# Kernel optimization log

Hardware: AMD Instinct MI355X
Metric: run time of the kernel (lower is better)

## Reference

```python
"""Hybrid diffusion / flow-matching backbone: DEPTH layers of one trunk with two parallel head groups per layer.

Group A is a chunked spatial-gating token MLP (gMLP style); group B is a bidirectional chunked gated linear attention (GLA). Both read the same adaLN-modulated, RMS-normalised input, and their outputs are concatenated into one output projection. The channel mixer is a dense SwiGLU FFN. Sandwich RMSNorm (pre and post) surrounds every sub-layer, and an adaLN gate scales each residual update. Context tokens form an un-noised prefix that runs through the same weights, modulated by c_ctx.

Inputs:
  x      (BATCH, SEQ, D_MODEL)      latent tokens, raster order over a GRID_W-wide grid
  c      (BATCH, D_MODEL)           per-sample conditioning vector
  ctx    (BATCH, CTX_LEN, D_MODEL)  context token sequence
  c_ctx  (D_MODEL,)                 learned conditioning vector for context tokens
  per-layer weights stacked along a leading DEPTH axis
Output: (BATCH, SEQ, D_MODEL) latent stream.
"""
import jax, jax.numpy as jnp
from jax import lax

D_MODEL = 2048
BATCH = 4
SEQ = 4096
DEPTH = 4

GRID_W = 64
CTX_LEN = 256
CHUNK = 128
ROWS_PER_CHUNK = CHUNK // GRID_W
MIX_W = D_MODEL
A_WIDTH = MIX_W // 2
A_HEADS = 8
A_HEAD_DIM = A_WIDTH // A_HEADS
B_WIDTH = MIX_W - A_WIDTH
B_HEADS = 4
B_DV = B_WIDTH // B_HEADS
B_DK = B_DV // 2
B_KEY_W = B_HEADS * B_DK
GATE_RANK = 16
GATE_TAU = 16.0
FFN_HIDDEN = -(-8 * D_MODEL // (3 * 256)) * 256
P_IN = 2 * A_WIDTH + 2 * B_KEY_W + 2 * B_WIDTH + 2 * GATE_RANK
EPS = 1e-6


def rms_norm(x, g):
    xf = x.astype(jnp.float32)
    y = xf * lax.rsqrt(jnp.mean(xf * xf, axis=-1, keepdims=True) + EPS)
    return (y * g.astype(jnp.float32)).astype(x.dtype)


def layer_norm(x, g, b):
    xf = x.astype(jnp.float32)
    mu = jnp.mean(xf, axis=-1, keepdims=True)
    var = jnp.mean(jnp.square(xf - mu), axis=-1, keepdims=True)
    y = (xf - mu) * lax.rsqrt(var + EPS)
    return (y * g.astype(jnp.float32) + b.astype(jnp.float32)).astype(x.dtype)


def modulate(h, shift, scale):
    return h * (1 + scale) + shift


def split_proj(p):
    sizes = (A_WIDTH, A_WIDTH, B_KEY_W, B_KEY_W, B_WIDTH, B_WIDTH, GATE_RANK, GATE_RANK)
    out, start = [], 0
    for s in sizes:
        out.append(p[..., start:start + s])
        start += s
    return out


def spatial_gating(u, v, ln_g, ln_b, w_s, b_s, n_chunks):
    bsz, length, _ = u.shape
    u = jax.nn.gelu(u).reshape(bsz, n_chunks, CHUNK, A_HEADS, A_HEAD_DIM)
    v = jax.nn.gelu(v).reshape(bsz, length, A_HEADS, A_HEAD_DIM)
    v = layer_norm(v, ln_g.reshape(A_HEADS, A_HEAD_DIM), ln_b.reshape(A_HEADS, A_HEAD_DIM))
    v = v.reshape(bsz, n_chunks, CHUNK, A_HEADS, A_HEAD_DIM)
    mixed = jnp.einsum('hij,bnjhd->bnihd', w_s, v) + b_s.T[None, None, :, :, None]
    return (u * mixed).reshape(bsz, length, A_WIDTH)


def gla_prep(q, k, v, d_f, d_b, wd2_f, bd_f, wd2_b, bd_b):
    bsz, length, _ = q.shape
    def heads(t, d):
        return t.astype(jnp.float32).reshape(bsz, length, B_HEADS, d)
    q = heads(q, B_DK) * (B_DK ** -0.5)
    k = heads(k, B_DK)
    v = heads(v, B_DV)
    la_f = heads(jax.nn.log_sigmoid((d_f @ wd2_f + bd_f).astype(jnp.float32)) / GATE_TAU, B_DK)
    la_b = heads(jax.nn.log_sigmoid((d_b @ wd2_b + bd_b).astype(jnp.float32)) / GATE_TAU, B_DK)
    return q, k, v, la_f, la_b


def gla_scan(q, k, v, log_a, s0):
    bsz, length, nh, _ = q.shape
    n = length // CHUNK
    def to_chunks(t):
        return t.reshape(bsz, n, CHUNK, nh, t.shape[-1]).transpose(1, 0, 3, 2, 4)
    tri = jnp.tril(jnp.ones((CHUNK, CHUNK), dtype=bool))[None, None, :, :, None]
    def step(s, inp):
        qc, kc, vc, gc = inp
        b = jnp.cumsum(gc, axis=2)
        b_last = b[:, :, -1:, :]
        rel = jnp.where(tri, b[:, :, :, None, :] - b[:, :, None, :, :], -jnp.inf)
        scores = jnp.einsum('bhid,bhjd,bhijd->bhij', qc, kc, jnp.exp(rel))
        o = jnp.einsum('bhij,bhje->bhie', scores, vc) + jnp.einsum('bhid,bhde->bhie', qc * jnp.exp(b), s)
        s = jnp.exp(b_last[:, :, 0, :, None]) * s + jnp.einsum('bhjd,bhje->bhde', kc * jnp.exp(b_last - b), vc)
        return s, o
    s_fin, o = lax.scan(step, s0, (to_chunks(q), to_chunks(k), to_chunks(v), to_chunks(log_a)))
    o = o.transpose(1, 0, 3, 2, 4).reshape(bsz, length, nh, -1)
    return o, s_fin


def bidir_gla(px, pc):
    qx, kx, vx, fx, bx = px
    qc, kc, vc, fc, bc = pc
    s0 = jnp.zeros((qx.shape[0], B_HEADS, B_DK, B_DV), jnp.float32)
    flip = lambda t: jnp.flip(t, axis=1)
    oc_f, sc_f = gla_scan(qc, kc, vc, fc, s0)
    ox_f, _ = gla_scan(qx, kx, vx, fx, sc_f)
    oc_b, sc_b = gla_scan(flip(qc), flip(kc), flip(vc), flip(bc), s0)
    ox_b, _ = gla_scan(flip(qx), flip(kx), flip(vx), flip(bx), sc_b)
    return ox_f + flip(ox_b), oc_f + flip(oc_b)


def gla_out(o, g, out_g):
    bsz, length = o.shape[:2]
    y = o * lax.rsqrt(jnp.mean(o * o, axis=-1, keepdims=True) + EPS) * out_g.astype(jnp.float32).reshape(B_HEADS, B_DV)
    return y.reshape(bsz, length, B_WIDTH).astype(g.dtype) * jax.nn.silu(g)


def swiglu(h, w_in, w_out):
    a, b = jnp.split(h @ w_in, 2, axis=-1)
    return (jax.nn.silu(a) * b) @ w_out


def trunk_layer(x, xc, c_act, cc_act, w_mod, b_mod, g_pre_mix, g_post_mix, g_pre_ffn, g_post_ffn, w_in, ln_g, ln_b, w_s, b_s, wd2_f, bd_f, wd2_b, bd_b, out_g, w_out, w_ffn_in, w_ffn_out, rows, update_ctx):
    mod_x = jnp.split((c_act @ w_mod + b_mod)[:, None, :], 6, axis=-1)
    mod_c = jnp.split(cc_act @ w_mod + b_mod, 6, axis=-1)
    hx = modulate(rms_norm(x, g_pre_mix), mod_x[0], mod_x[1])
    hc = modulate(rms_norm(xc, g_pre_mix), mod_c[0], mod_c[1])
    ux, vx, qx, kx, vvx, gx, dfx, dbx = split_proj(hx @ w_in)
    uc, vc, qc, kc, vvc, gc, dfc, dbc = split_proj(hc @ w_in)
    gla_x, gla_c = bidir_gla(gla_prep(qx, kx, vvx, dfx, dbx, wd2_f, bd_f, wd2_b, bd_b),
                             gla_prep(qc, kc, vvc, dfc, dbc, wd2_f, bd_f, wd2_b, bd_b))
    a_x = spatial_gating(ux, vx, ln_g, ln_b, w_s, b_s, rows // ROWS_PER_CHUNK)
    y_x = jnp.concatenate([a_x, gla_out(gla_x, gx, out_g)], axis=-1) @ w_out
    x = x + mod_x[2] * rms_norm(y_x, g_post_mix)
    f_x = swiglu(modulate(rms_norm(x, g_pre_ffn), mod_x[3], mod_x[4]), w_ffn_in, w_ffn_out)
    x = x + mod_x[5] * rms_norm(f_x, g_post_ffn)
    if update_ctx:
        a_c = spatial_gating(uc, vc, ln_g, ln_b, w_s, b_s, xc.shape[1] // CHUNK)
        y_c = jnp.concatenate([a_c, gla_out(gla_c, gc, out_g)], axis=-1) @ w_out
        xc = xc + mod_c[2] * rms_norm(y_c, g_post_mix)
        f_c = swiglu(modulate(rms_norm(xc, g_pre_ffn), mod_c[3], mod_c[4]), w_ffn_in, w_ffn_out)
        xc = xc + mod_c[5] * rms_norm(f_c, g_post_ffn)
    return x, xc


def setup_inputs(seed: int = 0) -> dict:
    key = jax.random.key(seed)
    ks = iter(jax.random.split(key, 32))
    f32 = jnp.float32
    def nrm(shape, scale=1.0):
        return jax.random.normal(next(ks), shape, f32) * scale
    def gain(shape):
        return 1.0 + nrm(shape, 0.05)
    L = DEPTH
    return {
        'x': nrm((BATCH, SEQ, D_MODEL)),
        'c': nrm((BATCH, D_MODEL)),
        'ctx': nrm((BATCH, CTX_LEN, D_MODEL)),
        'c_ctx': nrm((D_MODEL,)),
        'w_mod': nrm((L, D_MODEL, 6 * D_MODEL), 0.5 * D_MODEL ** -0.5),
        'b_mod': nrm((L, 6 * D_MODEL), 0.01),
        'g_pre_mix': gain((L, D_MODEL)),
        'g_post_mix': gain((L, D_MODEL)),
        'g_pre_ffn': gain((L, D_MODEL)),
        'g_post_ffn': gain((L, D_MODEL)),
        'w_in': nrm((L, D_MODEL, P_IN), D_MODEL ** -0.5),
        'gmlp_ln_g': gain((L, A_WIDTH)),
        'gmlp_ln_b': nrm((L, A_WIDTH), 0.01),
        'gmlp_ws': nrm((L, A_HEADS, CHUNK, CHUNK), CHUNK ** -0.5),
        'gmlp_bs': gain((L, A_HEADS, CHUNK)),
        'gla_wd2_fwd': nrm((L, GATE_RANK, B_KEY_W), GATE_RANK ** -0.5),
        'gla_bd_fwd': nrm((L, B_KEY_W), 0.1),
        'gla_wd2_bwd': nrm((L, GATE_RANK, B_KEY_W), GATE_RANK ** -0.5),
        'gla_bd_bwd': nrm((L, B_KEY_W), 0.1),
        'gla_out_g': gain((L, B_WIDTH)),
        'w_out': nrm((L, MIX_W, D_MODEL), MIX_W ** -0.5),
        'w_ffn_in': nrm((L, D_MODEL, 2 * FFN_HIDDEN), D_MODEL ** -0.5),
        'w_ffn_out': nrm((L, FFN_HIDDEN, D_MODEL), FFN_HIDDEN ** -0.5),
    }


def reference(x, c, ctx, c_ctx, w_mod, b_mod, g_pre_mix, g_post_mix, g_pre_ffn, g_post_ffn, w_in, gmlp_ln_g, gmlp_ln_b, gmlp_ws, gmlp_bs, gla_wd2_fwd, gla_bd_fwd, gla_wd2_bwd, gla_bd_bwd, gla_out_g, w_out, w_ffn_in, w_ffn_out):
    rows = x.shape[1] // GRID_W
    c_act = jax.nn.silu(c)
    cc_act = jax.nn.silu(c_ctx)
    xc = ctx
    for i in range(DEPTH):
        x, xc = trunk_layer(x, xc, c_act, cc_act, w_mod[i], b_mod[i], g_pre_mix[i], g_post_mix[i], g_pre_ffn[i], g_post_ffn[i], w_in[i], gmlp_ln_g[i], gmlp_ln_b[i], gmlp_ws[i], gmlp_bs[i], gla_wd2_fwd[i], gla_bd_fwd[i], gla_wd2_bwd[i], gla_bd_bwd[i], gla_out_g[i], w_out[i], w_ffn_in[i], w_ffn_out[i], rows, i < DEPTH - 1)
    return x
```

## Files before the change

kernel.hip:

```cpp
#include <hip/hip_runtime.h>
#include <cstdio>
#include <cstdint>
namespace pg8 {
#define PG8_LAS __attribute__((address_space(3)))
typedef unsigned short bf16_t;
typedef short bf16x8 __attribute__((ext_vector_type(8)));
typedef float f32x4 __attribute__((ext_vector_type(4)));
typedef unsigned u32x4 __attribute__((ext_vector_type(4)));
constexpr int BM = 256, BK = 64, HALF = 128, HTB = HALF * BK * 2  , STAGE_BYTES = 8 * HTB, NXCD = 8, WGM = 8;

__host__ __device__ __forceinline__ int lds_byte(int r, int c) { const int st = (r >> 4) * 2 + (c >> 5), rr = r & 15, cc = c & 31, ob = rr * 64 + cc * 2; return st * 1024 + (ob ^ (((ob >> 9) & 1) << 5)); }
__host__ __device__ __forceinline__ void stage_rc(int b, int& R, int& C) { const int st = b / 1024, sb = b % 1024, swz = sb ^ (((sb >> 9) & 1) << 5); R = (st >> 1) * 16 + swz / 64; C = (st & 1) * 32 + (swz % 64) / 2; }
__host__ __device__ __forceinline__ int perm32(int rho) { const int n = rho >> 4, i = rho & 15; return 8 * (i >> 2) + 4 * n + (i & 3); }

struct Unit { int pm, pn, koff, ks; };
struct Gemm { const bf16_t* A; const bf16_t* Bt; int M, N, K, ld; };

struct StaticOrder {
    int nM, nN, nwg, G, c;
    __host__ __device__ void init(int M, int N, int G_, int c_) { nM = M / BM; nN = N / BM; nwg = nM * nN; G = G_; c = c_; }
    __host__ __device__ bool next(int i, Unit& u) const {
        const long L = (long)i * G + c; if (L >= nwg) return false;
        int wgid = (int)L; { const int q = nwg / NXCD, r = nwg % NXCD, xcd = wgid % NXCD, off = wgid / NXCD; wgid = (xcd < r ? xcd * (q + 1) : r * (q + 1) + (xcd - r) * q) + off; }
        const int nig = WGM * nN, gid = wgid / nig, fm = gid * WGM, gsz = (nM - fm) < WGM ? (nM - fm) : WGM;
// ... 317 lines not shown
#pragma unroll 8
        for (int i = 0; i < 32; ++i) { const int kk = 2 * i + (lane >> 5); scr[kk * 33 + (lane & 31)] = __builtin_nontemporal_load(W + (size_t)(k0 + kk) * Nsrc + c0 + (lane & 31)); }
    } else {
#pragma unroll 8
        for (int i = 0; i < 32; ++i) { const int kk = 2 * i + (lane >> 5); scr[kk * 33 + (lane & 31)] = 0.f; }
    }
    LDS_WAIT(); asm volatile("" ::: "memory");
    const int c = lane & 7;
#pragma unroll
    for (int j = 0; j < 4; ++j) { const int n = (lane >> 3) + 8 * j; const LAS float* s = scr + (8 * c) * 33 + n;
        u32x4 o; o.x = pk2(s[0 * 33], s[1 * 33]); o.y = pk2(s[2 * 33], s[3 * 33]); o.z = pk2(s[4 * 33], s[5 * 33]); o.w = pk2(s[6 * 33], s[7 * 33]);
        __builtin_nontemporal_store(o, (u32x4*)(T + (size_t)(n0 + n) * K + k0 + 8 * c)); }
    LDS_WAIT(); asm volatile("" ::: "memory");
}
__device__ __forceinline__ void conv_matrix(const float* W, bf16* T, int K, int Nsrc, int Ndst, int mode, int& it0, int gw, int ngw, LAS float* scr, int lane) {
    const int nblk = Ndst / 32, per_layer = (K / 64) * nblk, total = NL * per_layer;
    int first = ((gw - it0) % ngw + ngw) % ngw;
    for (int it = first; it < total; it += ngw) {
        const int l = it / per_layer, r = it % per_layer, kb = r / nblk, nb = r % nblk;
        transpose_item(W + (size_t)l * K * Nsrc, K, Nsrc, T + (size_t)l * Ndst * K, 32 * nb, map_col(mode, 32 * nb), 64 * kb, scr, lane);
    }
    it0 += total;
}
struct RowArgs { const float* xin_x; const float* xin_c; const float* YP; const bf16* Y; float* X; float* Xw; float* out; bf16* H; const float* modA; const float* modB; const float* gA; const float* gB; int mode; int write_h; int to_out; int pad; };
__device__ __forceinline__ void row_vectors(const RowArgs& a, LAS float* VEC, int tid) {
    for (int i = tid; i < 5 * (D / 4); i += 512) { const int r = i / (D / 4), c = (i % (D / 4)) * 4;
        if (a.mode != 0) { const f32x4 m = *(const f32x4*)(a.modA + (size_t)r * NMOD + (a.mode == 1 ? 2 : 5) * D + c), g = *(const f32x4*)(a.gA + c); *(LAS f32x4*)(VEC + (r * 3 + 0) * D + c) = m * g; }
        if (a.write_h) { const float* msh = (a.mode == 1 ? a.modA + (size_t)r * NMOD + 3 * D : a.modB + (size_t)r * NMOD);
            const f32x4 sh = *(const f32x4*)(msh + c), sc = *(const f32x4*)(msh + D + c), g = *(const f32x4*)(a.gB + c);
            *(LAS f32x4*)(VEC + (r * 3 + 1) * D + c) = g * (sc + 1.0f); *(LAS f32x4*)(VEC + (r * 3 + 2) * D + c) = sh; } }
}
__device__ __forceinline__ bool row_from_input(const RowArgs& a) { return !(a.mode == 2 || a.xin_x == nullptr); }
__device__ __forceinline__ f32x4 row_load_x(const RowArgs& a, int row, int off) {
    if (row_from_input(a)) { const float* p = row < MX ? a.xin_x + (size_t)row * D : a.xin_c + (size_t)(row - MX) * D; return __builtin_nontemporal_load((const f32x4*)(p + off)); }
    return __builtin_nontemporal_load((const f32x4*)(a.X + (size_t)row * D + off));
}
#define RCOL(lane, j) (8 * (lane) + 512 * ((j) >> 1) + 4 * ((j) & 1))
__device__ __forceinline__ void row_unpack8(const u32x4 w, f32x4& lo, f32x4& hi) {
    lo = (f32x4){__uint_as_float(w.x << 16), __uint_as_float(w.x & 0xffff0000u), __uint_as_float(w.y << 16), __uint_as_float(w.y & 0xffff0000u)};
    hi = (f32x4){__uint_as_float(w.z << 16), __uint_as_float(w.z & 0xffff0000u), __uint_as_float(w.w << 16), __uint_as_float(w.w & 0xffff0000u)};
}
__device__ __forceinline__ void row_finish(const RowArgs& a, int row, int lane, f32x4 (&x)[8], const f32x4 (&y)[8], const LAS float* VEC) {
    const LAS float* V0 = VEC + (mod_row(row) * 3) * D;
    if (a.mode != 0) {
        float ss = 0.f;
#pragma unroll
        for (int j = 0; j < 8; ++j) ss += (y[j][0] * y[j][0] + y[j][1] * y[j][1]) + (y[j][2] * y[j][2] + y[j][3] * y[j][3]);
        const float rstd = rsqrtf(wave_sum(ss) * (1.f / D) + EPS);
#pragma unroll
        for (int j = 0; j < 8; ++j) { const f32x4 mg = *(const LAS f32x4*)(V0 + RCOL(lane, j)); x[j] = x[j] + mg * (y[j] * rstd); }
        if (a.to_out) { if (row < MX) {
#pragma unroll
            for (int j = 0; j < 8; ++j) __builtin_nontemporal_store(x[j], (f32x4*)(a.out + (size_t)row * D + RCOL(lane, j))); } }
        else {
#pragma unroll
            for (int j = 0; j < 8; ++j) __builtin_nontemporal_store(x[j], (f32x4*)(a.Xw + (size_t)row * D + RCOL(lane, j))); }
    }
    if (a.write_h) {
        float ss = 0.f;
#pragma unroll
        for (int j = 0; j < 8; ++j) ss += (x[j][0] * x[j][0] + x[j][1] * x[j][1]) + (x[j][2] * x[j][2] + x[j][3] * x[j][3]);
        const float rstd = rsqrtf(wave_sum(ss) * (1.f / D) + EPS);
        bf16* hr = a.H + (size_t)row * D;
#pragma unroll
        for (int m = 0; m < 4; ++m) { f32x4 h[2];
#pragma unroll
            for (int t = 0; t < 2; ++t) { const int j = 2 * m + t; const f32x4 gs = *(const LAS f32x4*)(V0 + D + RCOL(lane, j)), sh = *(const LAS f32x4*)(V0 + 2 * D + RCOL(lane, j)); h[t] = (x[j] * rstd) * gs + sh; }
            u32x4 w; w.x = pk2(h[0][0], h[0][1]); w.y = pk2(h[0][2], h[0][3]); w.z = pk2(h[1][0], h[1][1]); w.w = pk2(h[1][2], h[1][3]); *(u32x4*)(hr + 8 * lane + 512 * m) = w; }
    }
}
__device__ __forceinline__ void row_pass(const RowArgs& a, int row, int lane, const LAS float* VEC) {
    f32x4 x[8], y[8];
#pragma unroll
    for (int j = 0; j < 8; ++j) x[j] = row_load_x(a, row, RCOL(lane, j));
    if (a.mode != 0) {
        if (a.YP != nullptr && row >= MX) {
            const float* yp = a.YP + (size_t)(row - MX) * D;
#pragma unroll
            for (int j = 0; j < 8; ++j) { f32x4 s = *(const f32x4*)(yp + RCOL(lane, j));
// ... 157 lines not shown
        for (int et = 0; et < 8; ++et) { acc[0][et] = mfma16(X[0], Y[et], acc[0][et]); acc[1][et] = mfma16(X[1], Y[et], acc[1][et]); } }
#pragma unroll
    for (int dt = 0; dt < 2; ++dt) { const int d0 = 32 * wdb + 16 * dt + 4 * g; const f32x4 dc = *(const LAS f32x4*)(DECL + d0);
#pragma unroll
        for (int et = 0; et < 8; ++et) { const int e = 128 * we + 16 * et + li; const f32x4 v = acc[dt][et] * dc; u32x2 w; w.x = pg8::cvt_pk_bf16(v[0], v[1]); w.y = pg8::cvt_pk_bf16(v[2], v[3]); *(u32x2*)(DS + ((size_t)unit * 256 + e) * 128 + d0) = w; } }
    __syncthreads();
}
__device__ __forceinline__ int gla_chain_cid(int s, int b, int dir) { return dir ? (s < 2 ? 128 + 2 * b + (1 - s) : 32 * b + 31 - (s - 2)) : (s < 2 ? 128 + 2 * b + s : 32 * b + (s - 2)); }
__device__ __forceinline__ void gla_g2_item(const bf16* DS, const float* DEC, bf16* SP, int item) {
    const int chain = item >> 13, ed = item & 8191, b = chain >> 3, h = (chain >> 1) & 3, dir = chain & 1, e = ed >> 5, d0 = (ed & 31) * 4;
    f32x4 S = {0.f, 0.f, 0.f, 0.f};
#pragma unroll 2
    for (int s = 0; s < 34; ++s) { const int cid = gla_chain_cid(s, b, dir), unit = (cid * 4 + h) * 2 + dir; const size_t off = ((size_t)unit * 256 + e) * 128 + d0;
        const f32x4 dec = *(const f32x4*)(DEC + (size_t)unit * 128 + d0); const u32x2 dw = *(const u32x2*)(DS + off);
        const f32x4 ds = {__uint_as_float(dw.x << 16), __uint_as_float(dw.x & 0xffff0000u), __uint_as_float(dw.y << 16), __uint_as_float(dw.y & 0xffff0000u)};
        u32x2 w; w.x = pk2(S[0], S[1]); w.y = pk2(S[2], S[3]); *(u32x2*)(SP + off) = w;
        S = dec * S + ds; }
}
__device__ __forceinline__ void gla_g3_unit(const bf16* P, const float* wd2f, const float* bdf, const float* wd2b, const float* bdb, const bf16* SP, const float* out_g, bf16* CAT, int cid, int h, LAS unsigned char* lds, int tid, int lane, int wave) {
    asm volatile("" : "+v"(tid));
    const int w = wave; (void)lane;
    const LAS unsigned char* QT = lds + L_QT; const LAS unsigned char* KT = lds + L_KT; LAS unsigned char* ST = lds + L_ST; const LAS unsigned char* V = lds + L_V;
    static_assert(L_KT == L_QT + 128 * PQ && 128 * PB * 4 <= 2 * 128 * PQ, "q~ and k~ tiles are adjacent and hold the b tile");
    f32x4 o[16];
#pragma unroll
    for (int et = 0; et < 16; ++et) o[et] = (f32x4){0.f, 0.f, 0.f, 0.f};
#pragma unroll
    for (int dir = 0; dir < 2; ++dir) {
        const int unit = (cid * 4 + h) * 2 + dir;
        { u32x4 rk[4], rq[4];
#pragma unroll
          for (int i = 0; i < 4; ++i) { const int idx = tid + 512 * i, row = idx >> 4, ch = idx & 15; const bf16* pr = P + (size_t)(cid * CH + row) * NP + h * 128 + ch * 8; rk[i] = *(const u32x4*)(pr + C_K); rq[i] = *(const u32x4*)(pr + C_Q); }
          LAS float* B = (LAS float*)(lds + L_QT);
          (void)gla_decay_tile(P, dir ? wd2b : wd2f, dir ? bdb : bdf, cid, h, dir, B, wave, tid);
          u32x4 vr[8]; if (dir == 0) v_tile_issue(P, cid, h, vr, tid);
          __syncthreads();
          u32x4 qw[4], kw[4];
#pragma unroll
          for (int i = 0; i < 4; ++i) { const int idx = tid + 512 * i, j = idx >> 4, c = idx & 15;
              const f32x4 b0 = *(const LAS f32x4*)(B + j * PB + 8 * c), b1 = *(const LAS f32x4*)(B + j * PB + 8 * c + 4);
              f32x4 q0, q1, k0, k1; row_unpack8(rq[i], q0, q1); row_unpack8(rk[i], k0, k1);
              f32x4 e0, e1;
#pragma unroll
              for (int t = 0; t < 4; ++t) { e0[t] = __expf(b0[t]); e1[t] = __expf(b1[t]); }
              q0 = q0 * e0 * 0.08838834764831845f; q1 = q1 * e1 * 0.08838834764831845f;
#pragma unroll
              for (int t = 0; t < 4; ++t) { k0[t] = k0[t] * __builtin_amdgcn_rcpf(e0[t]); k1[t] = k1[t] * __builtin_amdgcn_rcpf(e1[t]); }
              qw[i].x = pg8::cvt_pk_bf16(q0[0], q0[1]); qw[i].y = pg8::cvt_pk_bf16(q0[2], q0[3]); qw[i].z = pg8::cvt_pk_bf16(q1[0], q1[1]); qw[i].w = pg8::cvt_pk_bf16(q1[2], q1[3]);
              kw[i].x = pg8::cvt_pk_bf16(k0[0], k0[1]); kw[i].y = pg8::cvt_pk_bf16(k0[2], k0[3]); kw[i].z = pg8::cvt_pk_bf16(k1[0], k1[1]); kw[i].w = pg8::cvt_pk_bf16(k1[2], k1[3]); }
          if (dir == 0) v_tile_park(vr, lds + L_V, tid);
          __syncthreads();
#pragma unroll
          for (int i = 0; i < 4; ++i) { const int idx = tid + 512 * i, j = idx >> 4, c = idx & 15; *(LAS u32x4*)(lds + L_QT + j * PQ + c * 16) = qw[i]; *(LAS u32x4*)(lds + L_KT + j * PQ + c * 16) = kw[i]; }
          __syncthreads(); }
        int t2 = tid; asm volatile("" : "+v"(t2));
        const int g = (t2 >> 4) & 3, li = t2 & 15, q = li >> 2, p = li & 3;
        u32x4 sp[8];
#pragma unroll
        for (int i = 0; i < 8; ++i) sp[i] = *(const u32x4*)(SP + (size_t)unit * 32768 + (size_t)(tid + 512 * i) * 8);
        bf16x8 Yq[4];
#pragma unroll
        for (int ks = 0; ks < 4; ++ks) Yq[ks] = *(const LAS bf16x8*)(QT + (16 * w + li) * PQ + (32 * ks + 8 * g) * 2);
        bf16x8 Pf[4];
#pragma unroll
        for (int kp = 0; kp < 4; ++kp) {
            f32x4 s0 = {0.f, 0.f, 0.f, 0.f}, s1 = {0.f, 0.f, 0.f, 0.f};
            const int t0 = 2 * kp, t1 = 2 * kp + 1;
            const bool a0 = dir ? (t0 >= w) : (t0 <= w), a1 = dir ? (t1 >= w) : (t1 <= w);
            if (a0 && a1) {
                bf16x8 K0[4], K1[4];
#pragma unroll
                for (int ks = 0; ks < 4; ++ks) { K0[ks] = *(const LAS bf16x8*)(KT + (16 * t0 + li) * PQ + (32 * ks + 8 * g) * 2); K1[ks] = *(const LAS bf16x8*)(KT + (16 * t1 + li) * PQ + (32 * ks + 8 * g) * 2); }
#pragma unroll
                for (int ks = 0; ks < 4; ++ks) { s0 = mfma16(K0[ks], Yq[ks], s0); s1 = mfma16(K1[ks], Yq[ks], s1); }
            } else if (a0) {
                bf16x8 K0[4];
#pragma unroll
                for (int ks = 0; ks < 4; ++ks) K0[ks] = *(const LAS bf16x8*)(KT + (16 * t0 + li) * PQ + (32 * ks + 8 * g) * 2);
#pragma unroll
                for (int ks = 0; ks < 4; ++ks) s0 = mfma16(K0[ks], Yq[ks], s0);
            } else if (a1) {
                bf16x8 K1[4];
#pragma unroll
                for (int ks = 0; ks < 4; ++ks) K1[ks] = *(const LAS bf16x8*)(KT + (16 * t1 + li) * PQ + (32 * ks + 8 * g) * 2);
#pragma unroll
                for (int ks = 0; ks < 4; ++ks) s1 = mfma16(K1[ks], Yq[ks], s1);
            }
            if (t0 == w) {
#pragma unroll
                for (int r = 0; r < 4; ++r) { const bool keep = dir ? (4 * g + r >= li) : (4 * g + r <= li); s0[r] = keep ? s0[r] : 0.f; } }
            if (t1 == w) {
#pragma unroll
                for (int r = 0; r < 4; ++r) { const bool keep = dir ? (4 * g + r >= li) : (4 * g + r <= li); s1[r] = keep ? s1[r] : 0.f; } }
            u32x4 pw; pw.x = pg8::cvt_pk_bf16(s0[0], s0[1]); pw.y = pg8::cvt_pk_bf16(s0[2], s0[3]); pw.z = pg8::cvt_pk_bf16(s1[0], s1[1]); pw.w = pg8::cvt_pk_bf16(s1[2], s1[3]);
            Pf[kp] = __builtin_bit_cast(bf16x8, pw);
        }
#pragma unroll
        for (int kp = 0; kp < 4; ++kp) {
            const bool act = dir ? (2 * kp + 1 >= w) : (2 * kp <= w);
            if (act) {
#pragma unroll
                for (int hf = 0; hf < 2; ++hf) {
                    bf16x8 Xv[8];
#pragma unroll
                    for (int i = 0; i < 8; ++i) { const int et = 8 * hf + i; Xv[i] = cat8(tr_read(V + (32 * kp + 4 * g + q) * PV + (16 * et + 4 * p) * 2), tr_read(V + (32 * kp + 16 + 4 * g + q) * PV + (16 * et + 4 * p) * 2)); }
#pragma unroll
                    for (int i = 0; i < 8; ++i) o[8 * hf + i] = mfma16(Xv[i], Pf[kp], o[8 * hf + i]);
                }
            }
        }
        __syncthreads();
#pragma unroll
        for (int i = 0; i < 8; ++i) { const int idx = tid + 512 * i; *(LAS u32x4*)(ST + (idx >> 4) * PQ + (idx & 15) * 16) = sp[i]; }
        __syncthreads();
#pragma unroll
        for (int ks = 0; ks < 4; ++ks)
#pragma unroll
            for (int hf = 0; hf < 2; ++hf) {
                bf16x8 Xs[8];
#pragma unroll
                for (int i = 0; i < 8; ++i) Xs[i] = *(const LAS bf16x8*)(ST + (16 * (8 * hf + i) + li) * PQ + (32 * ks + 8 * g) * 2);
#pragma unroll
                for (int i = 0; i < 8; ++i) o[8 * hf + i] = mfma16(Xs[i], Yq[ks], o[8 * hf + i]);
            }
        __syncthreads();
    }
    int t3 = tid; asm volatile("" : "+v"(t3));
    const int g = (t3 >> 4) & 3, li = t3 & 15;
    float ss = 0.f;
#pragma unroll
    for (int et = 0; et < 16; ++et) ss += (o[et][0] * o[et][0] + o[et][1] * o[et][1]) + (o[et][2] * o[et][2] + o[et][3] * o[et][3]);
    ss += __shfl_xor(ss, 16); ss += __shfl_xor(ss, 32);
    const float rstd = rsqrtf(ss * (1.f / 256.f) + EPS);
    const size_t row = (size_t)cid * CH + 16 * w + li;
#pragma unroll
    for (int et = 0; et < 16; ++et) { const int e0 = h * 256 + 16 * et + 4 * g; const f32x4 gg = *(const f32x4*)(out_g + e0); const u32x2 gw = *(const u32x2*)(P + row * NP + C_G + e0);
        const float g0 = __uint_as_float(gw.x << 16), g1 = __uint_as_float(gw.x & 0xffff0000u), g2 = __uint_as_float(gw.y << 16), g3 = __uint_as_float(gw.y & 0xffff0000u);
        u32x2 ow; ow.x = pk2(o[et][0] * rstd * gg[0] * silu_acc(g0), o[et][1] * rstd * gg[1] * silu_acc(g1)); ow.y = pk2(o[et][2] * rstd * gg[2] * silu_acc(g2), o[et][3] * rstd * gg[3] * silu_acc(g3));
        *(u32x2*)(CAT + row * D + 1024 + e0) = ow; }
}

__device__ __forceinline__ void gmlp_unit_fast(const bf16* P, bf16* CAT, const float* ln_g, const float* ln_b, const bf16* WSB, const float* bs, int cid, int h, LAS unsigned char* lds, int tid, int wave) {
    asm volatile("" : "+v"(tid));
    LAS unsigned char* VL = lds;
    const int g = (tid >> 4) & 3, li = tid & 15, q = li >> 2, p = li & 3, w = wave;
    const size_t row = (size_t)cid * CH + 16 * w + li;
    bf16x8 Yw[4]; u32x2 uw[8];
#pragma unroll
    for (int ks = 0; ks < 4; ++ks) Yw[ks] = *(const bf16x8*)(WSB + ((size_t)(h * CH + 16 * w + li)) * CH + 32 * ks + 8 * g);
#pragma unroll
    for (int dt = 0; dt < 8; ++dt) uw[dt] = *(const u32x2*)(P + row * NP + C_U + h * 128 + 16 * dt + 4 * g);
    const float bsv = bs[h * CH + 16 * w + li];
    { const int j = tid >> 2, qd = tid & 3; const bf16* vp = P + (size_t)(cid * CH + j) * NP + C_V + h * 128 + qd * 32;
      float v[32]; float s = 0.f;
#pragma unroll
      for (int i = 0; i < 4; ++i) { const u32x4 w = *(const u32x4*)(vp + 8 * i);
#pragma unroll
          for (int e = 0; e < 4; ++e) { v[8 * i + 2 * e] = __uint_as_float(w[e] << 16); v[8 * i + 2 * e + 1] = __uint_as_float(w[e] & 0xffff0000u); } }
#pragma unroll
      for (int i = 0; i < 32; ++i) s += v[i];
      s += __shfl_xor(s, 1); s += __shfl_xor(s, 2); const float mu = s * (1.f / 128.f); float q = 0.f;
#pragma unroll
// ... 23 lines not shown
        u32x2 ow; ow.x = pk2(u0 * (acc[dt][0] + bsv), u1 * (acc[dt][1] + bsv)); ow.y = pk2(u2 * (acc[dt][2] + bsv), u3 * (acc[dt][3] + bsv));
        *(u32x2*)(CAT + row * D + c0) = ow; }
    __syncthreads();
}

constexpr int NPH = 2 + 9 * NL;
struct Args { const float* in[23]; float* out; unsigned char* ws; int ph_lo, ph_hi, li, pad; };

#ifndef DUP_MASK
#define DUP_MASK 0
#endif
#define REP(bit) for (int rep_ = 0; rep_ < (((DUP_MASK) >> (bit)) & 1) + 1; ++rep_)
#define IN(k) (lo <= (k) && (k) < hi)
#define PHASE_IDS() int tid = tid0; asm volatile("" : "+v"(tid)); const int lane = tid & 63, wave = __builtin_amdgcn_readfirstlane(tid >> 6), gw = bid * 8 + wave, ngw = G * 8; (void)lane; (void)gw; (void)ngw
#define SEAM(k) do { if (IN(k) && IN((k) + 1)) xcd_barrier(bar); } while (0)
template <int l> __device__ __forceinline__ void run_layer(const Args& a, LAS unsigned char* lds, const XcdBarrier& bar, int tid0, int G, int bid, int lo, int hi) {
    unsigned char* ws = a.ws;
    const float* x = a.in[0]; const float* ctx = a.in[2];
    const float* g_pre_mix = a.in[6]; const float* g_post_mix = a.in[7]; const float* g_pre_ffn = a.in[8]; const float* g_post_ffn = a.in[9];
    const float* ln_g = a.in[11]; const float* ln_b = a.in[12]; const float* gws = a.in[13]; const float* gbs = a.in[14];
    const float* wd2f = a.in[15]; const float* bdf = a.in[16]; const float* wd2b = a.in[17]; const float* bdb = a.in[18];
    const float* out_g = a.in[19];
    float* MOD = (float*)(ws + WS_MOD); bf16* WIN = (bf16*)(ws + WS_WIN); bf16* WOUT = (bf16*)(ws + WS_WOUT); bf16* WFI = (bf16*)(ws + WS_WFI); bf16* WFO = (bf16*)(ws + WS_WFO);
    float* X = (float*)(ws + WS_X); bf16* H = (bf16*)(ws + WS_H); bf16* P = (bf16*)(ws + WS_P); bf16* CAT = (bf16*)(ws + WS_CAT); bf16* Y = (bf16*)(ws + WS_Y); bf16* HID = (bf16*)(ws + WS_HID);
    bf16* DS = (bf16*)(ws + WS_DS); bf16* SP = (bf16*)(ws + WS_SP); float* DEC = (float*)(ws + WS_DEC); bf16* WSB = (bf16*)(ws + WS_WSB); bf16* QKG = (bf16*)(ws + WS_QK); float* YP = (float*)(ws + WS_YP);
        const int pb = 2 + 9 * l;
        constexpr bool LAST = (l == NL - 1);
        constexpr int NCH_OUT = LAST ? MX / CH : NCHUNK, MROWS = LAST ? MX : M;
        const float* modl = MOD + (size_t)l * 5 * NMOD;
        if (IN(pb + 0)) REP(1) { pg8::Gemm g{H, WIN + (size_t)l * NP * D, M, NP, D, D}; pg8::StaticOrder S; S.init(M, NP, G, bid); pg8::EpiProj E{P, NP, 8};
            pg8::gemm_phase<pg8::EpiProj, pg8::StaticOrder, true, true>(lds, g, S, E); }
        SEAM(pb + 0);
        constexpr int NGM = NCH_OUT * 8, NGM1 = 384;
        if (IN(pb + 1)) REP(2) { PHASE_IDS();
            for (int u = bid; u < NCHUNK * 8; u += G) { const int dir = u & 1, h = (u >> 1) & 3, cid = u >> 3;
                gla_g1_unit(P, (dir ? wd2b : wd2f) + l * 16 * 512, (dir ? bdb : bdf) + l * 512, DS, DEC, cid, h, dir, lds, tid, lane, wave); }
            if (G == 256) { if (bid >= 64) for (int u = bid - 64; u < NGM1; u += 192)
                gmlp_unit_fast(P, CAT, ln_g + l * 1024, ln_b + l * 1024, WSB + (size_t)l * 8 * CH * CH, gbs + l * 8 * CH, u >> 3, u & 7, lds, tid, wave); }
            else for (int u = bid; u < NGM1; u += G)
                gmlp_unit_fast(P, CAT, ln_g + l * 1024, ln_b + l * 1024, WSB + (size_t)l * 8 * CH * CH, gbs + l * 8 * CH, u >> 3, u & 7, lds, tid, wave);
        }
        SEAM(pb + 1);
        if (IN(pb + 2)) REP(3) { PHASE_IDS();
            for (int it = bid * 512 + tid; it < 32 * 8192; it += G * 512) gla_g2_item(DS, DEC, SP, it);
        }
        SEAM(pb + 2);
        if (IN(pb + 3)) REP(4) { PHASE_IDS();
            for (int u = bid; u < NCH_OUT * 4; u += G)
                gla_g3_unit(P, wd2f + l * 16 * 512, bdf + l * 512, wd2b + l * 16 * 512, bdb + l * 512, SP, out_g + l * 1024, CAT, u >> 2, u & 3, lds, tid, lane, wave);
            if (G == 256 && !LAST) { if (bid >= 32) for (int u = NGM1 + bid - 32; u < NGM; u += 224)
                gmlp_unit_fast(P, CAT, ln_g + l * 1024, ln_b + l * 1024, WSB + (size_t)l * 8 * CH * CH, gbs + l * 8 * CH, u >> 3, u & 7, lds, tid, wave); }
            else for (int u = NGM1 + bid; u < NGM; u += G)
                gmlp_unit_fast(P, CAT, ln_g + l * 1024, ln_b + l * 1024, WSB + (size_t)l * 8 * CH * CH, gbs + l * 8 * CH, u >> 3, u & 7, lds, tid, wave);
        }
        SEAM(pb + 3);
        if (IN(pb + 4)) REP(5) { { pg8::Gemm g{CAT, WOUT + (size_t)l * D * D, MX, D, D, D}; pg8::StaticOrder S; S.init(MX, D, G, bid); pg8::EpiProj E{Y, D, 0};
              pg8::gemm_phase<pg8::EpiProj, pg8::StaticOrder, true, true>(lds, g, S, E); }
            if (!LAST) { pg8::Gemm g{CAT + (size_t)MX * D, WOUT + (size_t)l * D * D, MC, D, D, D}; pg8::SplitOrder S; S.init(MC / 256, D / 256, D / 64, bid); pg8::EpiPartF32 E{YP, D, 0, (size_t)MC * D};
              pg8::gemm_phase<pg8::EpiPartF32, pg8::SplitOrder, false, true>(lds, g, S, E); } }
        SEAM(pb + 4);
        if (IN(pb + 5)) { PHASE_IDS();
            RowArgs r{}; r.xin_x = l == 0 ? x : nullptr; r.xin_c = l == 0 ? ctx : nullptr; r.Y = Y; r.YP = LAST ? nullptr : YP; r.X = X; r.Xw = X; r.H = H; r.modA = modl; r.gA = g_post_mix + l * D; r.gB = g_pre_ffn + l * D; r.mode = 1; r.write_h = 1;
            if ((DUP_MASK >> 8) & 1) { RowArgs d = r; d.Xw = (float*)HID; d.H = (bf16*)(ws + WS_QK); d.out = (float*)HID; row_phase(d, MROWS, lds, tid, lane, gw, ngw); }
            row_phase(r, MROWS, lds, tid, lane, gw, ngw);
        }
        SEAM(pb + 5);
        if (IN(pb + 6)) REP(6) { pg8::Gemm g{H, WFI + (size_t)l * 2 * FF * D, MROWS, 2 * FF, D, D}; pg8::StaticOrder S; S.init(MROWS, 2 * FF, G, bid); pg8::EpiSwiglu E{HID, FF};
            pg8::gemm_phase<pg8::EpiSwiglu, pg8::StaticOrder, true, true>(lds, g, S, E); }
        SEAM(pb + 6);
        if (IN(pb + 7)) REP(7) { { pg8::Gemm g{HID, WFO + (size_t)l * D * FF, MX, D, FF, FF}; pg8::StaticOrder S; S.init(MX, D, G, bid); pg8::EpiProj E{Y, D, 0};
              pg8::gemm_phase<pg8::EpiProj, pg8::StaticOrder, true, true>(lds, g, S, E); }
            if (!LAST) { pg8::Gemm g{HID + (size_t)MX * FF, WFO + (size_t)l * D * FF, MC, D, FF, FF}; pg8::SplitOrder S; S.init(MC / 256, D / 256, FF / 64, bid); pg8::EpiPartF32 E{YP, D, 0, (size_t)MC * D};
              pg8::gemm_phase<pg8::EpiPartF32, pg8::SplitOrder, false, true>(lds, g, S, E); } }
        SEAM(pb + 7);
        if (IN(pb + 8)) { PHASE_IDS();
            RowArgs r{}; r.Y = Y; r.YP = LAST ? nullptr : YP; r.X = X; r.Xw = X; r.out = a.out; r.H = H; r.modA = modl; r.modB = modl + 5 * NMOD; r.gA = g_post_ffn + l * D; r.gB = g_pre_mix + (l + 1 < NL ? l + 1 : l) * D; r.mode = 2; r.write_h = (l + 1 < NL); r.to_out = (l + 1 == NL);
            if ((DUP_MASK >> 8) & 1) { RowArgs d = r; d.Xw = (float*)HID; d.H = (bf16*)(ws + WS_QK); d.out = (float*)HID; row_phase(d, MROWS, lds, tid, lane, gw, ngw); }
            row_phase(r, MROWS, lds, tid, lane, gw, ngw);
        }
        SEAM(pb + 8);
}
__global__ void __launch_bounds__(512, 2) mega(Args a) {
    extern __shared__ __attribute__((aligned(16))) unsigned char lds_raw[];
    LAS unsigned char* lds = (LAS unsigned char*)lds_raw;
    const int tid0 = threadIdx.x;
    const int G = gridDim.x, bid = blockIdx.x;
    volatile LAS unsigned* MISC = (volatile LAS unsigned*)(lds + MISC_OFF);
    if (tid0 < 32) MISC[tid0] = 0u;
    __syncthreads();
    unsigned char* ws = a.ws;
    const int lo = a.ph_lo, hi = a.ph_hi;
    XcdBarrier bar; bar.bar = (unsigned*)(ws + WS_CTL) + CW_BAR + a.li * XCD_BAR_WORDS; bar.x = 0; bar.st = nullptr;
    if (hi - lo > 1) bar = xcd_barrier_post((unsigned*)(ws + WS_CTL) + CW_BAR + a.li * XCD_BAR_WORDS, MISC + 8);
    const float* x = a.in[0]; const float* c = a.in[1]; const float* ctx = a.in[2]; const float* cctx = a.in[3];
    const float* w_mod = a.in[4]; const float* b_mod = a.in[5];
    const float* g_pre_mix = a.in[6]; const float* g_post_mix = a.in[7]; const float* g_pre_ffn = a.in[8]; const float* g_post_ffn = a.in[9];
    const float* w_in = a.in[10]; const float* ln_g = a.in[11]; const float* ln_b = a.in[12]; const float* gws = a.in[13]; const float* gbs = a.in[14];
    const float* wd2f = a.in[15]; const float* bdf = a.in[16]; const float* wd2b = a.in[17]; const float* bdb = a.in[18];
    const float* out_g = a.in[19]; const float* w_out = a.in[20]; const float* w_fi = a.in[21]; const float* w_fo = a.in[22];
    float* MOD = (float*)(ws + WS_MOD); bf16* WIN = (bf16*)(ws + WS_WIN); bf16* WOUT = (bf16*)(ws + WS_WOUT); bf16* WFI = (bf16*)(ws + WS_WFI); bf16* WFO = (bf16*)(ws + WS_WFO);
    float* X = (float*)(ws + WS_X); bf16* H = (bf16*)(ws + WS_H); bf16* P = (bf16*)(ws + WS_P); bf16* CAT = (bf16*)(ws + WS_CAT); bf16* Y = (bf16*)(ws + WS_Y); bf16* HID = (bf16*)(ws + WS_HID);
    bf16* DS = (bf16*)(ws + WS_DS); bf16* SP = (bf16*)(ws + WS_SP); float* DEC = (float*)(ws + WS_DEC); bf16* WSB = (bf16*)(ws + WS_WSB); bf16* QKG = (bf16*)(ws + WS_QK); float* YP = (float*)(ws + WS_YP);

    if (IN(0)) REP(0) { PHASE_IDS();
        LAS float* act = (LAS float*)(lds + 8 * 8448);
        for (int i = tid; i < 5 * D; i += 512) { const int r = i / D, k = i % D; const float v = r < NB ? c[r * D + k] : cctx[k]; act[i] = silu_acc(v); }
        __syncthreads();
        for (int item = wave * G + bid; item < NL * (NMOD / 32); item += ngw) {
            const int cg = item % (NMOD / 32), l = item / (NMOD / 32), kq = lane >> 3;
            const int j = cg * 32 + 4 * (lane & 7);
            const float* w = w_mod + ((size_t)l * D + kq) * NMOD + j;
            f32x4 a0 = {0.f, 0.f, 0.f, 0.f}, a1 = a0, a2 = a0, a3 = a0, a4 = a0;
#pragma unroll 8
            for (int i = 0; i < D / 8; ++i) { const f32x4 xv = __builtin_nontemporal_load((const f32x4*)(w + (size_t)(8 * i) * NMOD)); const int k = 8 * i + kq;
                a0 += xv * act[0 * D + k]; a1 += xv * act[1 * D + k]; a2 += xv * act[2 * D + k]; a3 += xv * act[3 * D + k]; a4 += xv * act[4 * D + k]; }
#pragma unroll
            for (int t = 0; t < 4; ++t) {
#pragma unroll
                for (int o = 8; o < 64; o <<= 1) { a0[t] += __shfl_xor(a0[t], o); a1[t] += __shfl_xor(a1[t], o); a2[t] += __shfl_xor(a2[t], o); a3[t] += __shfl_xor(a3[t], o); a4[t] += __shfl_xor(a4[t], o); } }
            if (kq == 0) { const f32x4 bb = *(const f32x4*)(b_mod + (size_t)l * NMOD + j); float* o = MOD + (size_t)l * 5 * NMOD + j;
                *(f32x4*)(o) = a0 + bb; *(f32x4*)(o + NMOD) = a1 + bb; *(f32x4*)(o + 2 * NMOD) = a2 + bb; *(f32x4*)(o + 3 * NMOD) = a3 + bb; *(f32x4*)(o + 4 * NMOD) = a4 + bb; }
        }
        for (int it = bid * 512 + tid; it < NL * 8 * CH * CH / 8; it += G * 512) { const f32x4 a0 = *(const f32x4*)(gws + (size_t)it * 8), a1 = *(const f32x4*)(gws + (size_t)it * 8 + 4);
            u32x4 o; o.x = pk2(a0[0], a0[1]); o.y = pk2(a0[2], a0[3]); o.z = pk2(a1[0], a1[1]); o.w = pk2(a1[2], a1[3]); *(u32x4*)(WSB + (size_t)it * 8) = o; }
// ... 48 lines not shown
```

Baseline: 7.709 ms.

## Store residual stream in bf16 and re-tile GLA output accumulation per wave

```diff
diff --git a/kernel.hip b/kernel.hip
--- a/kernel.hip
+++ b/kernel.hip
@@ -363,7 +363,7 @@
     }
     it0 += total;
 }
-struct RowArgs { const float* xin_x; const float* xin_c; const float* YP; const bf16* Y; float* X; float* Xw; float* out; bf16* H; const float* modA; const float* modB; const float* gA; const float* gB; int mode; int write_h; int to_out; int pad; };
+struct RowArgs { const float* xin_x; const float* xin_c; const float* YP; const bf16* Y; bf16* X; bf16* Xw; float* out; bf16* H; const float* modA; const float* modB; const float* gA; const float* gB; int mode; int write_h; int to_out; int pad; };
 __device__ __forceinline__ void row_vectors(const RowArgs& a, LAS float* VEC, int tid) {
     for (int i = tid; i < 5 * (D / 4); i += 512) { const int r = i / (D / 4), c = (i % (D / 4)) * 4;
         if (a.mode != 0) { const f32x4 m = *(const f32x4*)(a.modA + (size_t)r * NMOD + (a.mode == 1 ? 2 : 5) * D + c), g = *(const f32x4*)(a.gA + c); *(LAS f32x4*)(VEC + (r * 3 + 0) * D + c) = m * g; }
@@ -374,7 +374,8 @@
 __device__ __forceinline__ bool row_from_input(const RowArgs& a) { return !(a.mode == 2 || a.xin_x == nullptr); }
 __device__ __forceinline__ f32x4 row_load_x(const RowArgs& a, int row, int off) {
     if (row_from_input(a)) { const float* p = row < MX ? a.xin_x + (size_t)row * D : a.xin_c + (size_t)(row - MX) * D; return __builtin_nontemporal_load((const f32x4*)(p + off)); }
-    return __builtin_nontemporal_load((const f32x4*)(a.X + (size_t)row * D + off));
+    const u32x2 w = __builtin_nontemporal_load((const u32x2*)(a.X + (size_t)row * D + off));
+    return (f32x4){__uint_as_float(w.x << 16), __uint_as_float(w.x & 0xffff0000u), __uint_as_float(w.y << 16), __uint_as_float(w.y & 0xffff0000u)};
 }
 #define RCOL(lane, j) (8 * (lane) + 512 * ((j) >> 1) + 4 * ((j) & 1))
 __device__ __forceinline__ void row_unpack8(const u32x4 w, f32x4& lo, f32x4& hi) {
@@ -395,7 +396,7 @@
             for (int j = 0; j < 8; ++j) __builtin_nontemporal_store(x[j], (f32x4*)(a.out + (size_t)row * D + RCOL(lane, j))); } }
         else {
 #pragma unroll
-            for (int j = 0; j < 8; ++j) __builtin_nontemporal_store(x[j], (f32x4*)(a.Xw + (size_t)row * D + RCOL(lane, j))); }
+            for (int m = 0; m < 4; ++m) { u32x4 w; w.x = pk2(x[2 * m][0], x[2 * m][1]); w.y = pk2(x[2 * m][2], x[2 * m][3]); w.z = pk2(x[2 * m + 1][0], x[2 * m + 1][1]); w.w = pk2(x[2 * m + 1][2], x[2 * m + 1][3]); __builtin_nontemporal_store(w, (u32x4*)(a.Xw + (size_t)row * D + 8 * lane + 512 * m)); } }
     }
     if (a.write_h) {
         float ss = 0.f;
@@ -599,9 +600,11 @@
     const int w = wave; (void)lane;
     const LAS unsigned char* QT = lds + L_QT; const LAS unsigned char* KT = lds + L_KT; LAS unsigned char* ST = lds + L_ST; const LAS unsigned char* V = lds + L_V;
     static_assert(L_KT == L_QT + 128 * PQ && 128 * PB * 4 <= 2 * 128 * PQ, "q~ and k~ tiles are adjacent and hold the b tile");
-    f32x4 o[16];
-#pragma unroll
-    for (int et = 0; et < 16; ++et) o[et] = (f32x4){0.f, 0.f, 0.f, 0.f};
+    f32x4 o[2][8];
+#pragma unroll
+    for (int et = 0; et < 2; ++et)
+#pragma unroll
+        for (int it = 0; it < 8; ++it) o[et][it] = (f32x4){0.f, 0.f, 0.f, 0.f};
 #pragma unroll
     for (int dir = 0; dir < 2; ++dir) {
         const int unit = (cid * 4 + h) * 2 + dir;
@@ -632,15 +635,17 @@
           __syncthreads(); }
         int t2 = tid; asm volatile("" : "+v"(t2));
         const int g = (t2 >> 4) & 3, li = t2 & 15, q = li >> 2, p = li & 3;
-        u32x4 sp[8];
-#pragma unroll
-        for (int i = 0; i < 8; ++i) sp[i] = *(const u32x4*)(SP + (size_t)unit * 32768 + (size_t)(tid + 512 * i) * 8);
-        bf16x8 Yq[4];
-#pragma unroll
-        for (int ks = 0; ks < 4; ++ks) Yq[ks] = *(const LAS bf16x8*)(QT + (16 * w + li) * PQ + (32 * ks + 8 * g) * 2);
-        bf16x8 Pf[4];
-#pragma unroll
-        for (int kp = 0; kp < 4; ++kp) {
+        bf16x8 XS[2][4];
+#pragma unroll
+        for (int et = 0; et < 2; ++et)
+#pragma unroll
+            for (int ks = 0; ks < 4; ++ks) XS[et][ks] = *(const bf16x8*)(SP + (size_t)unit * 32768 + (size_t)(32 * w + 16 * et + li) * 128 + 32 * ks + 8 * g);
+        u32x2 pw[8];
+        { bf16x8 Yq[4];
+#pragma unroll
+          for (int ks = 0; ks < 4; ++ks) Yq[ks] = *(const LAS bf16x8*)(QT + (16 * w + li) * PQ + (32 * ks + 8 * g) * 2);
+#pragma unroll
+          for (int kp = 0; kp < 4; ++kp) {
             f32x4 s0 = {0.f, 0.f, 0.f, 0.f}, s1 = {0.f, 0.f, 0.f, 0.f};
             const int t0 = 2 * kp, t1 = 2 * kp + 1;
             const bool a0 = dir ? (t0 >= w) : (t0 <= w), a1 = dir ? (t1 >= w) : (t1 <= w);
@@ -669,52 +674,62 @@
             if (t1 == w) {
 #pragma unroll
                 for (int r = 0; r < 4; ++r) { const bool keep = dir ? (4 * g + r >= li) : (4 * g + r <= li); s1[r] = keep ? s1[r] : 0.f; } }
-            u32x4 pw; pw.x = pg8::cvt_pk_bf16(s0[0], s0[1]); pw.y = pg8::cvt_pk_bf16(s0[2], s0[3]); pw.z = pg8::cvt_pk_bf16(s1[0], s1[1]); pw.w = pg8::cvt_pk_bf16(s1[2], s1[3]);
-            Pf[kp] = __builtin_bit_cast(bf16x8, pw);
-        }
-#pragma unroll
-        for (int kp = 0; kp < 4; ++kp) {
-            const bool act = dir ? (2 * kp + 1 >= w) : (2 * kp <= w);
-            if (act) {
-#pragma unroll
-                for (int hf = 0; hf < 2; ++hf) {
-                    bf16x8 Xv[8];
-#pragma unroll
-                    for (int i = 0; i < 8; ++i) { const int et = 8 * hf + i; Xv[i] = cat8(tr_read(V + (32 * kp + 4 * g + q) * PV + (16 * et + 4 * p) * 2), tr_read(V + (32 * kp + 16 + 4 * g + q) * PV + (16 * et + 4 * p) * 2)); }
-#pragma unroll
-                    for (int i = 0; i < 8; ++i) o[8 * hf + i] = mfma16(Xv[i], Pf[kp], o[8 * hf + i]);
-                }
-            }
+            pw[t0].x = pg8::cvt_pk_bf16(s0[0], s0[1]); pw[t0].y = pg8::cvt_pk_bf16(s0[2], s0[3]); pw[t1].x = pg8::cvt_pk_bf16(s1[0], s1[1]); pw[t1].y = pg8::cvt_pk_bf16(s1[2], s1[3]);
+          } }
+        __syncthreads();
+        LAS unsigned char* PT = lds + L_KT;
+#pragma unroll
+        for (int jt = 0; jt < 8; ++jt) *(LAS u32x2*)(PT + (16 * w + li) * PQ + (16 * jt + 4 * g) * 2) = pw[jt];
+        bf16x8 Xv[2][4];
+#pragma unroll
+        for (int et = 0; et < 2; ++et)
+#pragma unroll
+            for (int kp = 0; kp < 4; ++kp) Xv[et][kp] = cat8(tr_read(V + (32 * kp + 8 * g + q) * PV + (32 * w + 16 * et + 4 * p) * 2), tr_read(V + (32 * kp + 8 * g + q + 4) * PV + (32 * w + 16 * et + 4 * p) * 2));
+        __syncthreads();
+#pragma unroll
+        for (int it = 0; it < 8; ++it) {
+            bf16x8 Yi[4];
+#pragma unroll
+            for (int ks = 0; ks < 4; ++ks) Yi[ks] = *(const LAS bf16x8*)(QT + (16 * it + li) * PQ + (32 * ks + 8 * g) * 2);
+            bf16x8 Pf[4];
+#pragma unroll
+            for (int kp = 0; kp < 4; ++kp) { const bool act = dir ? (kp >= (it >> 1)) : (kp <= (it >> 1)); if (act) Pf[kp] = *(const LAS bf16x8*)(PT + (16 * it + li) * PQ + (32 * kp + 8 * g) * 2); }
+#pragma unroll
+            for (int ks = 0; ks < 4; ++ks) { o[0][it] = mfma16(XS[0][ks], Yi[ks], o[0][it]); o[1][it] = mfma16(XS[1][ks], Yi[ks], o[1][it]); }
+#pragma unroll
+            for (int kp = 0; kp < 4; ++kp) { const bool act = dir ? (kp >= (it >> 1)) : (kp <= (it >> 1));
+                if (act) { o[0][it] = mfma16(Xv[0][kp], Pf[kp], o[0][it]); o[1][it] = mfma16(Xv[1][kp], Pf[kp], o[1][it]); } }
         }
         __syncthreads();
-#pragma unroll
-        for (int i = 0; i < 8; ++i) { const int idx = tid + 512 * i; *(LAS u32x4*)(ST + (idx >> 4) * PQ + (idx & 15) * 16) = sp[i]; }
-        __syncthreads();
-#pragma unroll
-        for (int ks = 0; ks < 4; ++ks)
-#pragma unroll
-            for (int hf = 0; hf < 2; ++hf) {
-                bf16x8 Xs[8];
-#pragma unroll
-                for (int i = 0; i < 8; ++i) Xs[i] = *(const LAS bf16x8*)(ST + (16 * (8 * hf + i) + li) * PQ + (32 * ks + 8 * g) * 2);
-#pragma unroll
-                for (int i = 0; i < 8; ++i) o[8 * hf + i] = mfma16(Xs[i], Yq[ks], o[8 * hf + i]);
-            }
-        __syncthreads();
     }
     int t3 = tid; asm volatile("" : "+v"(t3));
     const int g = (t3 >> 4) & 3, li = t3 & 15;
-    float ss = 0.f;
-#pragma unroll
-    for (int et = 0; et < 16; ++et) ss += (o[et][0] * o[et][0] + o[et][1] * o[et][1]) + (o[et][2] * o[et][2] + o[et][3] * o[et][3]);
-    ss += __shfl_xor(ss, 16); ss += __shfl_xor(ss, 32);
-    const float rstd = rsqrtf(ss * (1.f / 256.f) + EPS);
-    const size_t row = (size_t)cid * CH + 16 * w + li;
-#pragma unroll
-    for (int et = 0; et < 16; ++et) { const int e0 = h * 256 + 16 * et + 4 * g; const f32x4 gg = *(const f32x4*)(out_g + e0); const u32x2 gw = *(const u32x2*)(P + row * NP + C_G + e0);
-        const float g0 = __uint_as_float(gw.x << 16), g1 = __uint_as_float(gw.x & 0xffff0000u), g2 = __uint_as_float(gw.y << 16), g3 = __uint_as_float(gw.y & 0xffff0000u);
-        u32x2 ow; ow.x = pk2(o[et][0] * rstd * gg[0] * silu_acc(g0), o[et][1] * rstd * gg[1] * silu_acc(g1)); ow.y = pk2(o[et][2] * rstd * gg[2] * silu_acc(g2), o[et][3] * rstd * gg[3] * silu_acc(g3));
-        *(u32x2*)(CAT + row * D + 1024 + e0) = ow; }
+    u32x2 gwv[2][8];
+#pragma unroll
+    for (int et = 0; et < 2; ++et)
+#pragma unroll
+        for (int it = 0; it < 8; ++it) gwv[et][it] = *(const u32x2*)(P + ((size_t)cid * CH + 16 * it + li) * NP + C_G + h * 256 + 32 * w + 16 * et + 4 * g);
+    LAS float* RED = (LAS float*)(lds + L_DF);
+#pragma unroll
+    for (int it = 0; it < 8; ++it) { float s = 0.f;
+#pragma unroll
+        for (int et = 0; et < 2; ++et) s += (o[et][it][0] * o[et][it][0] + o[et][it][1] * o[et][it][1]) + (o[et][it][2] * o[et][it][2] + o[et][it][3] * o[et][it][3]);
+        s += __shfl_xor(s, 16); s += __shfl_xor(s, 32);
+        if (g == 0) RED[w * 128 + 16 * it + li] = s; }
+    __syncthreads();
+    f32x4 gg[2];
+#pragma unroll
+    for (int et = 0; et < 2; ++et) gg[et] = *(const f32x4*)(out_g + h * 256 + 32 * w + 16 * et + 4 * g);
+#pragma unroll
+    for (int it = 0; it < 8; ++it) { float tot = 0.f;
+#pragma unroll
+        for (int ww = 0; ww < 8; ++ww) tot += RED[ww * 128 + 16 * it + li];
+        const float rstd = rsqrtf(tot * (1.f / 256.f) + EPS); const size_t row = (size_t)cid * CH + 16 * it + li;
+#pragma unroll
+        for (int et = 0; et < 2; ++et) { const u32x2 gw = gwv[et][it];
+            const float g0 = __uint_as_float(gw.x << 16), g1 = __uint_as_float(gw.x & 0xffff0000u), g2 = __uint_as_float(gw.y << 16), g3 = __uint_as_float(gw.y & 0xffff0000u);
+            u32x2 ow; ow.x = pk2(o[et][it][0] * rstd * gg[et][0] * silu_acc(g0), o[et][it][1] * rstd * gg[et][1] * silu_acc(g1)); ow.y = pk2(o[et][it][2] * rstd * gg[et][2] * silu_acc(g2), o[et][it][3] * rstd * gg[et][3] * silu_acc(g3));
+            *(u32x2*)(CAT + row * D + 1024 + h * 256 + 32 * w + 16 * et + 4 * g) = ow; } }
 }
 
 __device__ __forceinline__ void gmlp_unit_fast(const bf16* P, bf16* CAT, const float* ln_g, const float* ln_b, const bf16* WSB, const float* bs, int cid, int h, LAS unsigned char* lds, int tid, int wave) {
@@ -784,7 +799,7 @@
     const float* wd2f = a.in[15]; const float* bdf = a.in[16]; const float* wd2b = a.in[17]; const float* bdb = a.in[18];
     const float* out_g = a.in[19];
     float* MOD = (float*)(ws + WS_MOD); bf16* WIN = (bf16*)(ws + WS_WIN); bf16* WOUT = (bf16*)(ws + WS_WOUT); bf16* WFI = (bf16*)(ws + WS_WFI); bf16* WFO = (bf16*)(ws + WS_WFO);
-    float* X = (float*)(ws + WS_X); bf16* H = (bf16*)(ws + WS_H); bf16* P = (bf16*)(ws + WS_P); bf16* CAT = (bf16*)(ws + WS_CAT); bf16* Y = (bf16*)(ws + WS_Y); bf16* HID = (bf16*)(ws + WS_HID);
+    bf16* X = (bf16*)(ws + WS_X); bf16* H = (bf16*)(ws + WS_H); bf16* P = (bf16*)(ws + WS_P); bf16* CAT = (bf16*)(ws + WS_CAT); bf16* Y = (bf16*)(ws + WS_Y); bf16* HID = (bf16*)(ws + WS_HID);
     bf16* DS = (bf16*)(ws + WS_DS); bf16* SP = (bf16*)(ws + WS_SP); float* DEC = (float*)(ws + WS_DEC); bf16* WSB = (bf16*)(ws + WS_WSB); bf16* QKG = (bf16*)(ws + WS_QK); float* YP = (float*)(ws + WS_YP);
         const int pb = 2 + 9 * l;
         constexpr bool LAST = (l == NL - 1);
@@ -823,7 +838,7 @@
         SEAM(pb + 4);
         if (IN(pb + 5)) { PHASE_IDS();
             RowArgs r{}; r.xin_x = l == 0 ? x : nullptr; r.xin_c = l == 0 ? ctx : nullptr; r.Y = Y; r.YP = LAST ? nullptr : YP; r.X = X; r.Xw = X; r.H = H; r.modA = modl; r.gA = g_post_mix + l * D; r.gB = g_pre_ffn + l * D; r.mode = 1; r.write_h = 1;
-            if ((DUP_MASK >> 8) & 1) { RowArgs d = r; d.Xw = (float*)HID; d.H = (bf16*)(ws + WS_QK); d.out = (float*)HID; row_phase(d, MROWS, lds, tid, lane, gw, ngw); }
+            if ((DUP_MASK >> 8) & 1) { RowArgs d = r; d.Xw = (bf16*)HID; d.H = (bf16*)(ws + WS_QK); d.out = (float*)HID; row_phase(d, MROWS, lds, tid, lane, gw, ngw); }
             row_phase(r, MROWS, lds, tid, lane, gw, ngw);
         }
         SEAM(pb + 5);
@@ -837,7 +852,7 @@
         SEAM(pb + 7);
         if (IN(pb + 8)) { PHASE_IDS();
             RowArgs r{}; r.Y = Y; r.YP = LAST ? nullptr : YP; r.X = X; r.Xw = X; r.out = a.out; r.H = H; r.modA = modl; r.modB = modl + 5 * NMOD; r.gA = g_post_ffn + l * D; r.gB = g_pre_mix + (l + 1 < NL ? l + 1 : l) * D; r.mode = 2; r.write_h = (l + 1 < NL); r.to_out = (l + 1 == NL);
-            if ((DUP_MASK >> 8) & 1) { RowArgs d = r; d.Xw = (float*)HID; d.H = (bf16*)(ws + WS_QK); d.out = (float*)HID; row_phase(d, MROWS, lds, tid, lane, gw, ngw); }
+            if ((DUP_MASK >> 8) & 1) { RowArgs d = r; d.Xw = (bf16*)HID; d.H = (bf16*)(ws + WS_QK); d.out = (float*)HID; row_phase(d, MROWS, lds, tid, lane, gw, ngw); }
             row_phase(r, MROWS, lds, tid, lane, gw, ngw);
         }
         SEAM(pb + 8);
@@ -861,7 +876,7 @@
     const float* wd2f = a.in[15]; const float* bdf = a.in[16]; const float* wd2b = a.in[17]; const float* bdb = a.in[18];
     const float* out_g = a.in[19]; const float* w_out = a.in[20]; const float* w_fi = a.in[21]; const float* w_fo = a.in[22];
     float* MOD = (float*)(ws + WS_MOD); bf16* WIN = (bf16*)(ws + WS_WIN); bf16* WOUT = (bf16*)(ws + WS_WOUT); bf16* WFI = (bf16*)(ws + WS_WFI); bf16* WFO = (bf16*)(ws + WS_WFO);
-    float* X = (float*)(ws + WS_X); bf16* H = (bf16*)(ws + WS_H); bf16* P = (bf16*)(ws + WS_P); bf16* CAT = (bf16*)(ws + WS_CAT); bf16* Y = (bf16*)(ws + WS_Y); bf16* HID = (bf16*)(ws + WS_HID);
+    bf16* X = (bf16*)(ws + WS_X); bf16* H = (bf16*)(ws + WS_H); bf16* P = (bf16*)(ws + WS_P); bf16* CAT = (bf16*)(ws + WS_CAT); bf16* Y = (bf16*)(ws + WS_Y); bf16* HID = (bf16*)(ws + WS_HID);
     bf16* DS = (bf16*)(ws + WS_DS); bf16* SP = (bf16*)(ws + WS_SP); float* DEC = (float*)(ws + WS_DEC); bf16* WSB = (bf16*)(ws + WS_WSB); bf16* QKG = (bf16*)(ws + WS_QK); float* YP = (float*)(ws + WS_YP);
 
     if (IN(0)) REP(0) { PHASE_IDS();
```

Measured after the change: 7.548 ms. -2.1%, faster.
